# Performance work log

Measured on AMD Instinct MI355X. Metric: run time of the kernel, lower is better.

Reference implementation:

```python
"""One inference step of a hybrid diffusion / flow-matching backbone (4 trunk layers).

Every layer: sandwich-normed, adaLN-modulated macaron SwiGLU half-step FFN -> parallel head-group
token mixing (A: 2-D neighbourhood attention 8 heads, B: FNet Fourier mixing 4 channel groups,
C: chunked gMLP spatial gating 4 head groups) sharing one combined input projection and one output
projection -> second macaron SwiGLU half-step FFN.

Group (i) context pass: x_prompt (BATCH, SEQ, D_MODEL) runs the context path (modulated by c_ctx,
context reads only context). Group (ii) denoising step: x_sample (DEC_BATCH, DEC_SEQ, D_MODEL) latent
grid tokens (GRID_W columns, DEC_SEQ // GRID_W rows) modulated by c (DEC_BATCH, D_MODEL), attending to
cached context keys/values for PAST_LEN context tokens.

Inputs (cache): cache_k, cache_v (DEC_BATCH, DEPTH, PAST_LEN, N_HEADS_A, HEAD_DIM).
Returns the tuple
  (y_prompt (BATCH, SEQ, D_MODEL),
   y_sample (DEC_BATCH, DEC_SEQ, D_MODEL),
   new_k (BATCH, DEPTH, SEQ, N_HEADS_A, HEAD_DIM),
   new_v (BATCH, DEPTH, SEQ, N_HEADS_A, HEAD_DIM)).
"""
import jax, jax.numpy as jnp
from jax import lax
import numpy as np

D_MODEL = 1024
BATCH = 16
SEQ = 256
DEPTH = 4
DEC_BATCH = 4
DEC_SEQ = 1024
PAST_LEN = 256

GRID_W = 64
HEAD_DIM = 64
WIDTH_A = D_MODEL // 2
N_HEADS_A = WIDTH_A // HEAD_DIM
WIDTH_B = D_MODEL // 4
N_GROUPS_B = 4
GROUP_B = WIDTH_B // N_GROUPS_B
WIDTH_C = D_MODEL // 4
N_GROUPS_C = 4
GROUP_C = WIDTH_C // N_GROUPS_C
CHUNK = 128
MIX_WIDTH = WIDTH_A + WIDTH_B + WIDTH_C
PROJ_WIDTH = 3 * WIDTH_A + WIDTH_B + 2 * WIDTH_C
WIN_ROWS_MAX = 8
WIN_COLS = 16
D_FF = ((8 * D_MODEL // 3 + 127) // 128) * 128
N_SUB = 3
EPS = 1e-6
NEG = -1e30


def rmsnorm(x, g):
    xf = x.astype(jnp.float32)
    y = xf * lax.rsqrt(jnp.mean(xf * xf, axis=-1, keepdims=True) + EPS)
    return (y * g.astype(jnp.float32)).astype(x.dtype)


def modulate(x, g, shift, scale):
    return rmsnorm(x, g) * (1 + scale) + shift


def swiglu(h, w_in, w_out):
    gate, up = jnp.split(h @ w_in, 2, axis=-1)
    return (jax.nn.silu(gate) * up) @ w_out


def context_attention(q, k, v):
    B, S, H, Dh = q.shape
    s = jnp.einsum('bqhd,bkhd->bhqk', q, k).astype(jnp.float32) * (Dh ** -0.5)
    p = jax.nn.softmax(s, axis=-1).astype(v.dtype)
    return jnp.einsum('bhqk,bkhd->bqhd', p, v).reshape(B, S, H * Dh)


def neighbourhood_attention(q, k, v, ck, cv, rpb):
    B, N, H, Dh = q.shape
    rows = N // GRID_W
    wr = min(WIN_ROWS_MAX, rows)
    r = np.arange(rows)
    row_start = np.clip(r - wr // 2, 0, rows - wr)
    row_idx = row_start[:, None] + np.arange(wr)[None, :]
    j = np.arange(GRID_W)
    col_start = np.clip(j - WIN_COLS // 2, 0, GRID_W - WIN_COLS)
    col_mask = (j[None, :] >= col_start[:, None]) & (j[None, :] < col_start[:, None] + WIN_COLS)
    row_off = row_idx - r[:, None] + WIN_ROWS_MAX - 1
    col_off = np.clip(j[None, :] - j[:, None] + WIN_COLS - 1, 0, 2 * WIN_COLS - 2)
    bias = rpb[:, row_off[:, None, :, None], col_off[None, :, None, :]]

    qg = q.reshape(B, rows, GRID_W, H, Dh)
    kg = k.reshape(B, rows, GRID_W, H, Dh)[:, row_idx]
    vg = v.reshape(B, rows, GRID_W, H, Dh)[:, row_idx]
    scale = Dh ** -0.5
    s_loc = jnp.einsum('brqhd,brakhd->bhrqak', qg, kg).astype(jnp.float32) * scale + bias.astype(jnp.float32)[None]
    s_loc = jnp.where(col_mask[None, None, None, :, None, :], s_loc, NEG)
    s_ctx = jnp.einsum('brqhd,bchd->bhrqc', qg, ck).astype(jnp.float32) * scale
    L = wr * GRID_W
    s = jnp.concatenate([s_loc.reshape(B, H, rows, GRID_W, L), s_ctx], axis=-1)
    p = jax.nn.softmax(s, axis=-1).astype(v.dtype)
    p_loc = p[..., :L].reshape(B, H, rows, GRID_W, wr, GRID_W)
    p_ctx = p[..., L:]
    o = jnp.einsum('bhrqak,brakhd->brqhd', p_loc, vg) + jnp.einsum('bhrqc,bchd->brqhd', p_ctx, cv)
    return o.reshape(B, N, H * Dh)


def fourier_mix(f):
    B, N, _ = f.shape
    fg = f.reshape(B, N, N_GROUPS_B, GROUP_B).astype(jnp.float32)
    out = jnp.fft.fftn(fg, axes=(1, 3), norm='ortho').real
    return out.reshape(B, N, WIDTH_B).astype(f.dtype)


def gmlp_mix(z, gn, ws, gb):
    B, N, _ = z.shape
    u, v = jnp.split(jax.nn.gelu(z), 2, axis=-1)
    shp = (B, N // CHUNK, CHUNK, N_GROUPS_C, GROUP_C)
    u = u.reshape(shp)
    vf = v.reshape(shp).astype(jnp.float32)
    mu = jnp.mean(vf, axis=-1, keepdims=True)
    var = jnp.mean(jnp.square(vf - mu), axis=-1, keepdims=True)
    vn = ((vf - mu) * lax.rsqrt(var + EPS) * gn.astype(jnp.float32)).astype(z.dtype)
    sp = jnp.einsum('gpq,bnqgc->bnpgc', ws, vn) + gb.T[:, :, None]
    return (u * sp).reshape(B, N, WIDTH_C)


def trunk_layer(x, mod, npre, npost, fw_in, fw_out, w_in, w_out, gn, ws, gb, attn_fn):
    B, N, _ = x.shape
    h = modulate(x, npre[0], mod[:, :, 0], mod[:, :, 1])
    x = x + 0.5 * mod[:, :, 2] * rmsnorm(swiglu(h, fw_in[0], fw_out[0]), npost[0])

    h = modulate(x, npre[1], mod[:, :, 3], mod[:, :, 4])
    z = h @ w_in
    q, k, v, f, g = jnp.split(z, [WIDTH_A, 2 * WIDTH_A, 3 * WIDTH_A, 3 * WIDTH_A + WIDTH_B], axis=-1)
    q = q.reshape(B, N, N_HEADS_A, HEAD_DIM)
    k = k.reshape(B, N, N_HEADS_A, HEAD_DIM)
    v = v.reshape(B, N, N_HEADS_A, HEAD_DIM)
    o = jnp.concatenate([attn_fn(q, k, v), fourier_mix(f), gmlp_mix(g, gn, ws, gb)], axis=-1)
    x = x + mod[:, :, 5] * rmsnorm(o @ w_out, npost[1])

    h = modulate(x, npre[2], mod[:, :, 6], mod[:, :, 7])
    x = x + 0.5 * mod[:, :, 8] * rmsnorm(swiglu(h, fw_in[1], fw_out[1]), npost[2])
    return x, k, v


def setup_inputs(seed: int = 0) -> dict:
    key = jax.random.key(seed)
    ks = jax.random.split(key, 20)
    nrm = jax.random.normal
    f32 = jnp.float32
    return {
        'x_prompt': nrm(ks[0], (BATCH, SEQ, D_MODEL), f32),
        'x_sample': nrm(ks[1], (DEC_BATCH, DEC_SEQ, D_MODEL), f32),
        'cache_k': nrm(ks[2], (DEC_BATCH, DEPTH, PAST_LEN, N_HEADS_A, HEAD_DIM), f32),
        'cache_v': nrm(ks[3], (DEC_BATCH, DEPTH, PAST_LEN, N_HEADS_A, HEAD_DIM), f32),
        'c': nrm(ks[4], (DEC_BATCH, D_MODEL), f32),
        'c_ctx': nrm(ks[5], (D_MODEL,), f32),
        'ada_w': nrm(ks[6], (DEPTH, D_MODEL, 3 * N_SUB * D_MODEL), f32) * (0.5 * D_MODEL ** -0.5),
        'ada_b': nrm(ks[7], (DEPTH, 3 * N_SUB * D_MODEL), f32) * 0.02,
        'norm_pre': 1.0 + 0.01 * nrm(ks[8], (DEPTH, N_SUB, D_MODEL), f32),
        'norm_post': 1.0 + 0.01 * nrm(ks[9], (DEPTH, N_SUB, D_MODEL), f32),
        'ffn_w_in': nrm(ks[10], (DEPTH, 2, D_MODEL, 2 * D_FF), f32) * D_MODEL ** -0.5,
        'ffn_w_out': nrm(ks[11], (DEPTH, 2, D_FF, D_MODEL), f32) * D_FF ** -0.5,
        'w_in': nrm(ks[12], (DEPTH, D_MODEL, PROJ_WIDTH), f32) * D_MODEL ** -0.5,
        'w_out': nrm(ks[13], (DEPTH, MIX_WIDTH, D_MODEL), f32) * MIX_WIDTH ** -0.5,
        'rpb': nrm(ks[14], (DEPTH, N_HEADS_A, 2 * WIN_ROWS_MAX - 1, 2 * WIN_COLS - 1), f32) * 0.1,
        'gmlp_norm': 1.0 + 0.01 * nrm(ks[15], (DEPTH, N_GROUPS_C, GROUP_C), f32),
        'gmlp_w': nrm(ks[16], (DEPTH, N_GROUPS_C, CHUNK, CHUNK), f32) * CHUNK ** -0.5,
        'gmlp_b': 1.0 + 0.01 * nrm(ks[17], (DEPTH, N_GROUPS_C, CHUNK), f32),
    }


def reference(x_prompt, x_sample, cache_k, cache_v, c, c_ctx, ada_w, ada_b, norm_pre, norm_post,
              ffn_w_in, ffn_w_out, w_in, w_out, rpb, gmlp_norm, gmlp_w, gmlp_b):
    xp = x_prompt
    xs = x_sample
    new_ks = []
    new_vs = []
    for l in range(DEPTH):
        mod_ctx = (jax.nn.silu(c_ctx) @ ada_w[l] + ada_b[l]).reshape(1, 1, 3 * N_SUB, D_MODEL)
        mod_lat = (jax.nn.silu(c) @ ada_w[l] + ada_b[l]).reshape(-1, 1, 3 * N_SUB, D_MODEL)
        xp, k_l, v_l = trunk_layer(xp, mod_ctx, norm_pre[l], norm_post[l], ffn_w_in[l], ffn_w_out[l],
                                   w_in[l], w_out[l], gmlp_norm[l], gmlp_w[l], gmlp_b[l],
                                   context_attention)
        new_ks.append(k_l)
        new_vs.append(v_l)
        ck = cache_k[:, l]
        cv = cache_v[:, l]
        rp = rpb[l]
        xs, _, _ = trunk_layer(xs, mod_lat, norm_pre[l], norm_post[l], ffn_w_in[l], ffn_w_out[l],
                               w_in[l], w_out[l], gmlp_norm[l], gmlp_w[l], gmlp_b[l],
                               lambda q, k, v: neighbourhood_attention(q, k, v, ck, cv, rp))
    new_k = jnp.stack(new_ks, axis=1)
    new_v = jnp.stack(new_vs, axis=1)
    return (xp, xs, new_k, new_v)
```

## Files before the change

### kernel.hip

```cpp
#include <hip/hip_runtime.h>
#include <hip/hip_cooperative_groups.h>
#include <cstdio>
#include <cstdint>
namespace cg = cooperative_groups;

#define LAS __attribute__((address_space(3)))
typedef unsigned short bf16_t;
typedef short bf16x8 __attribute__((ext_vector_type(8)));
typedef float f32x4 __attribute__((ext_vector_type(4)));
typedef unsigned u32x4 __attribute__((ext_vector_type(4)));
typedef unsigned u32x2 __attribute__((ext_vector_type(2)));

constexpr int DM = 1024, MTOK = 8192, MPR = 4096, FF = 2816, NFI = 2 * FF, NMI = 2560, NLAYER = 4;
constexpr int NWAVES = 8, NTHR = 512;
constexpr int LDS_BYTES = 147456;
constexpr float EPS = 1e-6f;

constexpr size_t MiB = 1u << 20;
constexpr size_t WS_CTL = 0, CTL_BYTES = 65536;
constexpr size_t WS_MOD = 1 * MiB;
constexpr size_t WS_DFTS = 2 * MiB;
constexpr size_t WS_DFTP = 6 * MiB;
constexpr size_t WS_CK = 7 * MiB;
constexpr size_t WS_CVT = 11 * MiB;
// ... 130 lines not shown
                    for (int n = 0; n < 2; ++n) acc[a][b][m][n] = (f32x4){0.f, 0.f, 0.f, 0.f};
        cur = nxt; cA = nA; cB = nB; ++ui;
        if constexpr (ALIGN_EPI) { if (wr == 1) PG8_BAR; }
    }
    PG8_WAIT_V(0);
    if constexpr (!ALIGN_EPI) { if (wr == 0) PG8_BAR; }
    PG8_BAR;
#undef PG8_SA
#undef PG8_SB
#undef PG8_STAGE
#undef PG8_LDA
#undef PG8_LDB
#undef PG8_MMA
#undef PG8_WAIT_V
#undef PG8_WAIT_L
#undef PG8_BAR
#undef PG8_SCHED
}
}

__device__ __forceinline__ float silu_f(float v) { return v * __builtin_amdgcn_rcpf(1.f + __expf(-v)); }
__device__ __forceinline__ float gelu_tanh_f(float v) { const float u = 0.7978845608f * (v + 0.044715f * v * v * v); const float t = __expf(2.f * u); const float th = 1.f - 2.f * __builtin_amdgcn_rcpf(t + 1.f); return 0.5f * v * (1.f + th); }

struct EpiSwiglu {
    static constexpr bool PERM = true;
    unsigned char* ws;
    __device__ __forceinline__ void operator()(const f32x4 (&acc)[2][2][4][2], const pg8::Unit& u, int wr, int wc, int fr, int fq) const {
        bf16_t* A2 = (bf16_t*)(ws + WS_A2);
        const int row0 = u.pm * 256 + wr * 64 + fr, col0 = u.pn * 128 + wc * 32 + 8 * fq;
#pragma unroll
        for (int ai = 0; ai < 2; ++ai)
#pragma unroll
            for (int m = 0; m < 4; ++m) {
                const f32x4 g0 = acc[ai][0][m][0], g1 = acc[ai][0][m][1], u0 = acc[ai][1][m][0], u1 = acc[ai][1][m][1];
                u32x4 w;
                w.x = cvt_pk_bf16(silu_f(g0[0]) * u0[0], silu_f(g0[1]) * u0[1]); w.y = cvt_pk_bf16(silu_f(g0[2]) * u0[2], silu_f(g0[3]) * u0[3]);
                w.z = cvt_pk_bf16(silu_f(g1[0]) * u1[0], silu_f(g1[1]) * u1[1]); w.w = cvt_pk_bf16(silu_f(g1[2]) * u1[2], silu_f(g1[3]) * u1[3]);
                *(u32x4*)(A2 + (size_t)(row0 + ai * 128 + m * 16) * FF + col0) = w;
            }
    }
};
struct EpiF32 {
    static constexpr bool PERM = true;
    unsigned char* ws;
    __device__ __forceinline__ void operator()(const f32x4 (&acc)[2][2][4][2], const pg8::Unit& u, int wr, int wc, int fr, int fq) const {
        bf16_t* base = (bf16_t*)(ws + WS_Y) + (size_t)u.ks * MTOK * DM + (size_t)(u.pm * 256 + wr * 64 + fr) * DM + u.pn * 256 + wc * 32 + 8 * fq;
#pragma unroll
        for (int ai = 0; ai < 2; ++ai)
#pragma unroll
            for (int m = 0; m < 4; ++m)
#pragma unroll
                for (int bj = 0; bj < 2; ++bj) { const f32x4 v0 = acc[ai][bj][m][0], v1 = acc[ai][bj][m][1];
                    u32x4 w; w.x = cvt_pk_bf16(v0[0], v0[1]); w.y = cvt_pk_bf16(v0[2], v0[3]); w.z = cvt_pk_bf16(v1[0], v1[1]); w.w = cvt_pk_bf16(v1[2], v1[3]);
                    *(u32x4*)(base + (size_t)(ai * 128 + m * 16) * DM + bj * 128) = w; }
    }
};
struct EpiMixIn {
    static constexpr bool PERM = true;
    unsigned char* ws; float* out; int l;
    __device__ __forceinline__ void operator()(const f32x4 (&acc)[2][2][4][2], const pg8::Unit& u, int wr, int wc, int fr, int fq) const {
        bf16_t* Qb = (bf16_t*)(ws + WS_Q); bf16_t* Kb = (bf16_t*)(ws + WS_K); bf16_t* VT = (bf16_t*)(ws + WS_VT); bf16_t* TT = (bf16_t*)(ws + WS_TT); bf16_t* Gb = (bf16_t*)(ws + WS_G);
        float* newk = out + (size_t)MTOK * DM; float* newv = newk + (size_t)16 * 4 * 256 * 512;
        const int pn = u.pn;
        const bool prompt = u.pm < 16;
#pragma unroll
        for (int ai = 0; ai < 2; ++ai)
#pragma unroll
            for (int m = 0; m < 4; ++m) {
                const int row = u.pm * 256 + ai * 128 + wr * 64 + m * 16 + fr;
                const int bb = prompt ? (row >> 8) : ((row - MPR) >> 10), tt = prompt ? (row & 255) : ((row - MPR) & 1023);
#pragma unroll
                for (int bj = 0; bj < 2; ++bj) {
                    const int ct = bj * 128 + wc * 32 + 8 * fq;
                    f32x4 v0 = acc[ai][bj][m][0], v1 = acc[ai][bj][m][1];
                    if (pn < 2) {
                        v0 = v0 * 0.125f; v1 = v1 * 0.125f; u32x4 w; w.x = cvt_pk_bf16(v0[0], v0[1]); w.y = cvt_pk_bf16(v0[2], v0[3]); w.z = cvt_pk_bf16(v1[0], v1[1]); w.w = cvt_pk_bf16(v1[2], v1[3]);
                        *(u32x4*)(Qb + (size_t)row * 512 + pn * 256 + ct) = w;
                    } else if (pn < 4) {
                        const int c0 = (pn - 2) * 256 + ct;
                        u32x4 w; w.x = cvt_pk_bf16(v0[0], v0[1]); w.y = cvt_pk_bf16(v0[2], v0[3]); w.z = cvt_pk_bf16(v1[0], v1[1]); w.w = cvt_pk_bf16(v1[2], v1[3]);
                        { const int hd = c0 >> 6, dd = c0 & 63;
                          bf16_t* kd = prompt ? Kb + ((size_t)((bb * 8 + hd) * 256 + tt)) * 64 + dd : Kb + 2097152 + ((size_t)((bb * 8 + hd) * 1024 + tt)) * 64 + dd;
                          *(u32x4*)kd = w; }
                        if (prompt) { float* o = newk + ((size_t)(bb * 4 + l) * 256 + tt) * 512 + c0; *(f32x4*)o = v0; *(f32x4*)(o + 4) = v1; }
                    } else if (pn < 6) {
                        const int c0 = (pn - 4) * 256 + ct;
                        if (prompt) { float* o = newv + ((size_t)(bb * 4 + l) * 256 + tt) * 512 + c0; *(f32x4*)o = v0; *(f32x4*)(o + 4) = v1; }
                        const int hd = c0 >> 6, dd = c0 & 63;
                        bf16_t* vt = prompt ? VT + ((size_t)((bb * 8 + hd) * 8 + (tt >> 5))) * 2048 + dd * 32 + (tt & 31) : VT + 2097152 + ((size_t)((bb * 8 + hd) * 16 + (tt >> 6))) * 4096 + dd * 64 + (tt & 63);
                        const size_t vp = prompt ? 32 : 64;
#pragma unroll
                        for (int i = 0; i < 4; ++i) { vt[(size_t)i * vp] = (bf16_t)(cvt_pk_bf16(v0[i], v0[i]) & 0xffffu); vt[(size_t)(i + 4) * vp] = (bf16_t)(cvt_pk_bf16(v1[i], v1[i]) & 0xffffu); }
                    } else if (pn < 8) {
                        const int half = pn - 6;
                        bf16_t* t = prompt ? TT + ((size_t)(bb * 256 + ct) * 512 + half * 256 + tt) : TT + 2097152 + ((size_t)(bb * 256 + ct) * 2048 + half * 1024 + tt);
                        const size_t tp = prompt ? 512 : 2048;
#pragma unroll
                        for (int i = 0; i < 4; ++i) { t[(size_t)i * tp] = (bf16_t)(cvt_pk_bf16(v0[i], v0[i]) & 0xffffu); t[(size_t)(i + 4) * tp] = (bf16_t)(cvt_pk_bf16(v1[i], v1[i]) & 0xffffu); }
                    } else {
                        u32x4 w; w.x = cvt_pk_bf16(gelu_tanh_f(v0[0]), gelu_tanh_f(v0[1])); w.y = cvt_pk_bf16(gelu_tanh_f(v0[2]), gelu_tanh_f(v0[3]));
                        w.z = cvt_pk_bf16(gelu_tanh_f(v1[0]), gelu_tanh_f(v1[1])); w.w = cvt_pk_bf16(gelu_tanh_f(v1[2]), gelu_tanh_f(v1[3]));
                        *(u32x4*)(Gb + (size_t)row * 512 + (pn - 8) * 256 + ct) = w;
                    }
                }
            }
    }
};
struct EpiFourier {
    static constexpr bool PERM = true;
    unsigned char* ws; int row0, rpb_;
    __device__ __forceinline__ void operator()(const f32x4 (&acc)[2][2][4][2], const pg8::Unit& u, int wr, int wc, int fr, int fq) const {
        bf16_t* O = (bf16_t*)(ws + WS_O);
        const int rowb = row0 + u.pn * rpb_ + u.pm * 256 + wr * 64 + fr;
#pragma unroll
        for (int ai = 0; ai < 2; ++ai)
#pragma unroll
            for (int m = 0; m < 4; ++m)
#pragma unroll
                for (int bj = 0; bj < 2; ++bj) {
                    const f32x4 v0 = acc[ai][bj][m][0], v1 = acc[ai][bj][m][1];
                    u32x4 w; w.x = cvt_pk_bf16(v0[0], v0[1]); w.y = cvt_pk_bf16(v0[2], v0[3]); w.z = cvt_pk_bf16(v1[0], v1[1]); w.w = cvt_pk_bf16(v1[2], v1[3]);
                    *(u32x4*)(O + (size_t)(rowb + ai * 128 + m * 16) * DM + 512 + bj * 128 + wc * 32 + 8 * fq) = w;
                }
    }
};

__device__ __forceinline__ void transpose_item(const float* W, int ldw, int k0, int n0, bf16_t* WT, int ldt, int drow0, LAS float* scr, int lane) {
    float v[32];
    const float* src = W + (size_t)(k0 + (lane >> 5)) * ldw + n0 + (lane & 31);
#pragma unroll
    for (int i = 0; i < 32; ++i) v[i] = __builtin_nontemporal_load(src + (size_t)(2 * i) * ldw);
#pragma unroll
    for (int i = 0; i < 32; ++i) scr[(2 * i + (lane >> 5)) * 33 + (lane & 31)] = v[i];
    LDS_WAIT(); asm volatile("" ::: "memory");
    const int c = lane & 7;
#pragma unroll
    for (int j = 0; j < 4; ++j) { const int n = (lane >> 3) + 8 * j; const LAS float* s = scr + (8 * c) * 33 + n;
        u32x4 o; o.x = cvt_pk_bf16(s[0 * 33], s[1 * 33]); o.y = cvt_pk_bf16(s[2 * 33], s[3 * 33]); o.z = cvt_pk_bf16(s[4 * 33], s[5 * 33]); o.w = cvt_pk_bf16(s[6 * 33], s[7 * 33]);
        *(u32x4*)(WT + (size_t)(drow0 + n) * ldt + k0 + 8 * c) = o; }
    LDS_WAIT(); asm volatile("" ::: "memory");
}

__device__ __forceinline__ void mod_items(const Params& p, LAS unsigned char* lds, int l, int first, int stride) {
    const int tid = opaque_tid(), lane = tid & 63, wave = __builtin_amdgcn_readfirstlane(tid >> 6);
    if (first >= 64) return;
    LAS float* sc = (LAS float*)lds;
    LAS float* red = (LAS float*)(lds + 20480);
    {   float cv[10];
#pragma unroll
        for (int j = 0; j < 10; ++j) { const int i = tid + j * NTHR, mi = i >> 10, k = i & 1023; cv[j] = mi == 0 ? p.c_ctx[k] : p.c[(mi - 1) * 1024 + k]; }
#pragma unroll
        for (int j = 0; j < 10; ++j) sc[tid + j * NTHR] = cv[j] * __builtin_amdgcn_rcpf(1.f + __expf(-cv[j]));
    }
    __syncthreads();
    float* part = (float*)(p.ws + WS_Y);
    for (int item = first; item < 64; item += stride) {
        const int cs = item >> 2, kq = item & 3, n0 = cs * 576, kbase = kq * 256 + wave * 32;
        const int ln = lane < 36 ? lane : 35;
        const float* wp = p.ada_w + ((size_t)l * 1024 + kbase) * 9216 + n0 + ln * 4;
        float sv[5];
#pragma unroll
        for (int mi = 0; mi < 5; ++mi) sv[mi] = sc[mi * 1024 + kbase + (lane & 31)];
        f32x4 acc[4][5];
#pragma unroll
        for (int st = 0; st < 4; ++st)
#pragma unroll
            for (int mi = 0; mi < 5; ++mi) acc[st][mi] = (f32x4){0.f, 0.f, 0.f, 0.f};
#pragma unroll 1
        for (int rb = 0; rb < 32; rb += 4) {
            f32x4 w[4][4];
#pragma unroll
            for (int r = 0; r < 4; ++r)
#pragma unroll
                for (int st = 0; st < 4; ++st) w[r][st] = __builtin_nontemporal_load((const f32x4*)(wp + (size_t)(rb + r) * 9216 + st * 144));
#pragma unroll
            for (int r = 0; r < 4; ++r)
#pragma unroll
                for (int mi = 0; mi < 5; ++mi) { const float sm = __builtin_bit_cast(float, __builtin_amdgcn_readlane(__builtin_bit_cast(int, sv[mi]), rb + r));
#pragma unroll
                    for (int st = 0; st < 4; ++st) acc[st][mi] += w[r][st] * sm; }
        }
        if (lane < 36) {
#pragma unroll
            for (int st = 0; st < 4; ++st)
#pragma unroll
                for (int mi = 0; mi < 5; ++mi) *(LAS f32x4*)(red + (wave * 5 + mi) * 576 + st * 144 + lane * 4) = acc[st][mi];
        }
        __syncthreads();
        for (int o = tid; o < 2880; o += NTHR) { const int mi = o / 576, cc = o % 576; float sum = 0.f;
#pragma unroll
            for (int w = 0; w < 8; ++w) sum += red[(w * 5 + mi) * 576 + cc];
            const int n = n0 + cc; part[(size_t)kq * (NLAYER * 5 * 9216) + (size_t)(l * 5 + mi) * 9216 + n] = sum; }
        __syncthreads();
    }
}

__device__ __forceinline__ void fwi0_items(const Params& p, LAS unsigned char* lds, int l, int sfx, int first, int stride) {
    const int tid = opaque_tid(), lane = tid & 63, wave = __builtin_amdgcn_readfirstlane(tid >> 6);
    LAS float* scr = (LAS float*)(lds + wave * 8704);
    unsigned char* wl = p.ws + WS_W + (size_t)l * W_LAYER;
    constexpr int NIT = 16 * 176 + 44 * 32;
    const int f0 = first + wave; if (f0 >= NIT) return;
    const int nmine = (NIT - 1 - f0) / stride + 1;
#define FW_DEC(j_, S_, LDW_, D_, LDT_) do { int r_ = f0 + (j_) * stride; \
        if (r_ < 16 * 176) { const int kb_ = r_ / 176, n0_ = (r_ % 176) * 32; \
            const int drow_ = n0_ < FF ? (n0_ >> 7) * 256 + (n0_ & 127) : ((n0_ - FF) >> 7) * 256 + 128 + ((n0_ - FF) & 127); \
            S_ = p.ffn_w_in + (size_t)(l * 2 + sfx) * 1024 * NFI + (size_t)(kb_ * 64 + (lane >> 5)) * NFI + n0_ + (lane & 31); LDW_ = NFI; \
            D_ = (bf16_t*)(wl + W_FWI + sfx * SZ_FWI) + (size_t)drow_ * 1024 + kb_ * 64; LDT_ = 1024; } \
        else { r_ -= 16 * 176; const int kb_ = r_ / 32, nb_ = r_ % 32; \
            S_ = p.ffn_w_out + (size_t)(l * 2 + sfx) * FF * 1024 + (size_t)(kb_ * 64 + (lane >> 5)) * 1024 + nb_ * 32 + (lane & 31); LDW_ = 1024; \
            D_ = (bf16_t*)(wl + W_FWO + sfx * SZ_FWO) + (size_t)(nb_ * 32) * FF + kb_ * 64; LDT_ = FF; } } while (0)
#define FW_LOAD(S_, LDW_, V) do { _Pragma("unroll") for (int i = 0; i < 32; ++i) V[i] = __builtin_nontemporal_load((S_) + (size_t)(2 * i) * (LDW_)); } while (0)
#define FW_STORE(D_, LDT_, V) do { _Pragma("unroll") for (int i = 0; i < 32; ++i) scr[(2 * i + (lane >> 5)) * 33 + (lane & 31)] = V[i]; \
        LDS_WAIT(); asm volatile("" ::: "memory"); const int c_ = lane & 7; \
        _Pragma("unroll") for (int j_ = 0; j_ < 4; ++j_) { const int n_ = (lane >> 3) + 8 * j_; const LAS float* q_ = scr + (8 * c_) * 33 + n_; \
            u32x4 o_; o_.x = cvt_pk_bf16(q_[0 * 33], q_[1 * 33]); o_.y = cvt_pk_bf16(q_[2 * 33], q_[3 * 33]); o_.z = cvt_pk_bf16(q_[4 * 33], q_[5 * 33]); o_.w = cvt_pk_bf16(q_[6 * 33], q_[7 * 33]); \
            *(u32x4*)((D_) + (size_t)n_ * (LDT_) + 8 * c_) = o_; } \
        LDS_WAIT(); asm volatile("" ::: "memory"); } while (0)
    const float* sA; bf16_t* dA; int wA_, tA_; const float* sB; bf16_t* dB; int wB_, tB_; float va[32], vb[32];
    FW_DEC(0, sA, wA_, dA, tA_); FW_LOAD(sA, wA_, va);
#pragma unroll 1
    for (int j = 0; j < nmine; j += 2) {
        FW_DEC(min(j + 1, nmine - 1), sB, wB_, dB, tB_); FW_LOAD(sB, wB_, vb);
        FW_STORE(dA, tA_, va);
        FW_DEC(min(j + 2, nmine - 1), sA, wA_, dA, tA_); FW_LOAD(sA, wA_, va);
        if (j + 1 < nmine) FW_STORE(dB, tB_, vb);
    }
#undef FW_DEC
#undef FW_LOAD
#undef FW_STORE
}

__device__ __forceinline__ void prologue(const Params& p, LAS unsigned char* lds, int G) {
    const int tid = opaque_tid(), lane = tid & 63, wave = __builtin_amdgcn_readfirstlane(tid >> 6);
    const int bx = blockIdx.x;
    unsigned char* ws = p.ws;
    mod_items(p, lds, bx >> 6, bx & 63, 64);
    LAS float* tabc = (LAS float*)(lds + 73728); LAS float* tabs = (LAS float*)(lds + 90112);
    for (int i = tid; i < 4096; i += NTHR) { const int j = ((i >> 6) * (i & 63)) & 63; tabc[i] = cospif((float)j * (1.f / 32.f)) * 0.125f; tabs[i] = sinpif((float)j * (1.f / 32.f)) * 0.125f; }
    __syncthreads();
    const int gw = bx * NWAVES + wave, NGW = G * NWAVES;
    LAS float* scr = (LAS float*)(lds + wave * 8704);
    for (int it = gw; it < NLAYER * 64 * 8; it += NGW) {
        const int l = it >> 9, r = (it >> 3) & 63, cq = it & 7;
        unsigned char* wl = ws + WS_W + (size_t)l * W_LAYER;
        const int kb = r >> 2, g = r & 3, k = kb * 64 + lane;
        const float* src = p.w_in + ((size_t)l * 1024 + k) * 2304 + 1536 + g * 64;
        f32x4 w[16];
#pragma unroll
        for (int i = 0; i < 16; ++i) w[i] = *(const f32x4*)(src + 4 * i);
        bf16_t* d1 = (bf16_t*)(wl + W_WIN) + (size_t)(1536 + g * 64) * 1024 + k; bf16_t* d2 = d1 + (size_t)256 * 1024;
        for (int cp = cq * 8; cp < cq * 8 + 8; ++cp) {
            float t1 = 0.f, t2 = 0.f;
#pragma unroll
            for (int c4 = 0; c4 < 16; ++c4) { const f32x4 tc = *(const LAS f32x4*)(tabc + cp * 64 + 4 * c4), ts = *(const LAS f32x4*)(tabs + cp * 64 + 4 * c4); const f32x4 wv = w[c4];
                t1 += (wv[0] * tc[0] + wv[1] * tc[1]) + (wv[2] * tc[2] + wv[3] * tc[3]); t2 += (wv[0] * ts[0] + wv[1] * ts[1]) + (wv[2] * ts[2] + wv[3] * ts[3]); }
            d1[(size_t)cp * 1024] = (bf16_t)(cvt_pk_bf16(t1, t1) & 0xffffu); d2[(size_t)cp * 1024] = (bf16_t)(cvt_pk_bf16(t2, t2) & 0xffffu);
        }
    }
    constexpr int I_FWI = 16 * 176, I_FWO = 44 * 32, I_QKV = 16 * 48, I_G = 16 * 16, I_WO = 16 * 32;
    constexpr int I_REST = 2 * I_FWO + I_QKV + I_G + I_WO, I_REST3 = I_QKV + I_G + I_WO, I_L0 = I_FWI + I_FWO + I_REST3, I_ALL = I_L0 + 3 * I_REST3;
#define TR_DECODE(it_, SRC, LDW, DST, LDT) do { int r_ = (it_), l_ = 0; \
        if (r_ >= I_L0) { r_ -= I_L0; l_ = 1 + r_ / I_REST3; r_ = r_ % I_REST3 + 2 * I_FWI + 2 * I_FWO; } \
        else if (r_ >= I_FWI + I_FWO) r_ += I_FWI + I_FWO; else if (r_ >= I_FWI) r_ += I_FWI; \
        unsigned char* wl_ = ws + WS_W + (size_t)l_ * W_LAYER; \
        if (r_ < 2 * I_FWI) { const int s_ = r_ / I_FWI; r_ %= I_FWI; const int kb_ = r_ / 176, n0_ = (r_ % 176) * 32; \
            const int drow_ = n0_ < FF ? (n0_ >> 7) * 256 + (n0_ & 127) : ((n0_ - FF) >> 7) * 256 + 128 + ((n0_ - FF) & 127); \
            SRC = p.ffn_w_in + (size_t)(l_ * 2 + s_) * 1024 * NFI + (size_t)(kb_ * 64) * NFI + n0_; LDW = NFI; DST = (bf16_t*)(wl_ + W_FWI + s_ * SZ_FWI) + (size_t)drow_ * 1024 + kb_ * 64; LDT = 1024; } \
        else { r_ -= 2 * I_FWI; \
          if (r_ < 2 * I_FWO) { const int s_ = r_ / I_FWO; r_ %= I_FWO; const int kb_ = r_ / 32, nb_ = r_ % 32; \
            SRC = p.ffn_w_out + (size_t)(l_ * 2 + s_) * FF * 1024 + (size_t)(kb_ * 64) * 1024 + nb_ * 32; LDW = 1024; DST = (bf16_t*)(wl_ + W_FWO + s_ * SZ_FWO) + (size_t)(nb_ * 32) * FF + kb_ * 64; LDT = FF; } \
          else { r_ -= 2 * I_FWO; \
            if (r_ < I_QKV) { const int kb_ = r_ / 48, nb_ = r_ % 48; SRC = p.w_in + (size_t)l_ * 1024 * 2304 + (size_t)(kb_ * 64) * 2304 + nb_ * 32; LDW = 2304; DST = (bf16_t*)(wl_ + W_WIN) + (size_t)(nb_ * 32) * 1024 + kb_ * 64; LDT = 1024; } \
            else { r_ -= I_QKV; \
              if (r_ < I_G) { const int kb_ = r_ / 16, nb_ = r_ % 16; SRC = p.w_in + (size_t)l_ * 1024 * 2304 + (size_t)(kb_ * 64) * 2304 + 1792 + nb_ * 32; LDW = 2304; DST = (bf16_t*)(wl_ + W_WIN) + (size_t)(2048 + nb_ * 32) * 1024 + kb_ * 64; LDT = 1024; } \
              else { r_ -= I_G; const int kb_ = r_ / 32, nb_ = r_ % 32; SRC = p.w_out + (size_t)l_ * 1024 * 1024 + (size_t)(kb_ * 64) * 1024 + nb_ * 32; LDW = 1024; DST = (bf16_t*)(wl_ + W_WOUT) + (size_t)(nb_ * 32) * 1024 + kb_ * 64; LDT = 1024; } } } } } while (0)
#define TR_LOAD(SRC, LDW, V) do { const float* s_ = (SRC) + (size_t)(lane >> 5) * (LDW) + (lane & 31); _Pragma("unroll") for (int i = 0; i < 32; ++i) V[i] = __builtin_nontemporal_load(s_ + (size_t)(2 * i) * (LDW)); } while (0)
#define TR_STORE(DST, LDT, V) do { _Pragma("unroll") for (int i = 0; i < 32; ++i) scr[(2 * i + (lane >> 5)) * 33 + (lane & 31)] = V[i]; \
        LDS_WAIT(); asm volatile("" ::: "memory"); const int c_ = lane & 7; \
// ... 275 lines not shown
        __builtin_amdgcn_s_sleep(1);
        if ((++sp & 255u) == 0u) { if (xb_ld(&bar[XB_TMO])) break; if (sp > XB_SPIN_CAP) { atomicAdd(&bar[XB_TMO], 1u); break; } }
    }
    nloc = mine > 0u ? mine : 1u; nx = cnt > 0u ? cnt : 1u;
}
__device__ __forceinline__ void xcd_barrier(unsigned* bar, volatile LAS unsigned* st) {
    asm volatile("s_waitcnt vmcnt(0)" ::: "memory");
    __syncthreads();
    if (opaque_tid() == 0) {
        __builtin_amdgcn_s_waitcnt(0);
        const unsigned x = xb_xcc_id();
        unsigned nloc = st[0], nx = st[1];
        if (nloc == 0u) { xcd_barrier_complete(bar, x, nloc, nx); st[0] = nloc; st[1] = nx; }
        const unsigned old = xb_add(&bar[XB_XSUB(x)], 1u);
        const unsigned gen = old / nloc;
        if (old + 1u == (gen + 1u) * nloc) {
            __builtin_amdgcn_fence(__ATOMIC_RELEASE, "agent");
            asm volatile("s_waitcnt vmcnt(0)" ::: "memory");
            const unsigned og = xb_add(&bar[XB_TOP], 1u);
            const unsigned tg = og / nx;
            if (og + 1u == (tg + 1u) * nx) xb_add(&bar[XB_TOPGEN], 1u);
            else XB_SPIN(xb_ld(&bar[XB_TOPGEN]) == tg, bar);
            __builtin_amdgcn_fence(__ATOMIC_ACQUIRE, "agent");
            xb_add(&bar[XB_XGEN(x)], 1u);
            asm volatile("s_waitcnt vmcnt(0)" ::: "memory");
        } else {
            XB_SPIN(xb_ld(&bar[XB_XGEN(x)]) == gen, bar);
            __builtin_amdgcn_fence(__ATOMIC_ACQUIRE, "agent");
            asm volatile("s_waitcnt vmcnt(0)" ::: "memory");
        }
    }
    __syncthreads();
}
constexpr int CW_BAR = 4096;
constexpr int LDS_BARW = 147200;

#ifndef PROBE_SYNC
#define PROBE_SYNC 0
#endif
#ifndef PROBE_MIX
#define PROBE_MIX 0
#endif
#ifndef PROBE_PRO
#define PROBE_PRO 0
#endif
#ifndef PROBE_NORM
#define PROBE_NORM 0
#endif
#ifndef PROBE_G
#define PROBE_G 0
#endif
#define XSYNC() xcd_barrier((unsigned*)(pp->ws + WS_CTL) + CW_BAR, (volatile LAS unsigned*)(lds + LDS_BARW))
#define GSYNC() do { LAUNDER(pp); XSYNC(); if (PROBE_SYNC) { LAUNDER(pp); XSYNC(); } } while (0)
#if defined(__HIP_DEVICE_COMPILE__)
typedef const __attribute__((address_space(4))) Params* PP;
#else
typedef const Params* PP;
#endif
#define LAUNDER(pp) asm volatile("" : "+s"(pp) :: "memory")
#define LOADP(pp) (*(const Params*)(pp))

__device__ __forceinline__ void norm_step(PP pp, int l, int sub, bool dummy = false) {
    const Params p = *pp;
    const int G = gridDim.x;
    const float* mod = (const float*)(p.ws + WS_MOD);
    if (sub == 0) { const int lp = l > 0 ? l - 1 : 0;
        norm_phase(p, G, l == 0, l > 0, true, 0.5f, dummy, mod + (size_t)lp * 5 * 9216 + 8 * 1024, p.norm_post + (lp * 3 + 2) * DM, mod + (size_t)l * 5 * 9216, p.norm_pre + (l * 3 + 0) * DM); }
    else if (sub == 1) norm_phase(p, G, false, true, true, 0.5f, dummy, mod + (size_t)l * 5 * 9216 + 2 * 1024, p.norm_post + (l * 3 + 0) * DM, mod + (size_t)l * 5 * 9216 + 3 * 1024, p.norm_pre + (l * 3 + 1) * DM);
    else if (sub == 2) norm_phase(p, G, false, true, true, 1.0f, dummy, mod + (size_t)l * 5 * 9216 + 5 * 1024, p.norm_post + (l * 3 + 1) * DM, mod + (size_t)l * 5 * 9216 + 6 * 1024, p.norm_pre + (l * 3 + 2) * DM);
    else norm_phase(p, G, false, true, false, 0.5f, dummy, mod + (size_t)3 * 5 * 9216 + 8 * 1024, p.norm_post + (3 * 3 + 2) * DM, mod, p.norm_pre);
}

__global__ void __launch_bounds__(NTHR, 2) fwd_kernel(Params p_unused) {
    extern __shared__ __attribute__((aligned(16))) unsigned char lds_raw[];
    LAS unsigned char* lds = (LAS unsigned char*)lds_raw;
    cg::grid_group grid = cg::this_grid();
    PP pp = (PP)__builtin_amdgcn_kernarg_segment_ptr();
    LAUNDER(pp);
    if (threadIdx.x == 0) { ((volatile LAS unsigned*)(lds + LDS_BARW))[0] = 0u; ((volatile LAS unsigned*)(lds + LDS_BARW))[1] = 0u;
        (void)xb_add((unsigned*)(pp->ws + WS_CTL) + CW_BAR + XB_XCNT(xb_xcc_id()), 1u); }
    __syncthreads();
    { const Params p = *pp; prologue(p, lds, gridDim.x); }
    if (PROBE_PRO) { GSYNC(); LAUNDER(pp); const Params p = *pp; prologue(p, lds, gridDim.x); }
    GSYNC();
    {
        LAUNDER(pp); const Params p = *pp; const int gt = opaque_bx() * NTHR + opaque_tid(), NGT = gridDim.x * NTHR;
        const f32x4* part = (const f32x4*)(p.ws + WS_Y); f32x4* mod4 = (f32x4*)(p.ws + WS_MOD);
        constexpr int NQ = NLAYER * 5 * 9216 / 4;
        for (int e = gt; e < NQ; e += NGT) { const int l = e / (5 * 2304), n4 = e % 2304;
            mod4[e] = ((part[e] + part[NQ + e]) + (part[2 * NQ + e] + part[3 * NQ + e])) + *(const f32x4*)(p.ada_b + l * 9216 + n4 * 4); }
    }
    GSYNC();
    if (gridDim.y == 0xFFFFu) grid.sync();

#pragma unroll 1
    for (int l = 0; l < NLAYER; ++l) {
        LAUNDER(pp);
        if (PROBE_NORM) { norm_step(pp, l, 0, true); LAUNDER(pp); }
        norm_step(pp, l, 0);
        GSYNC();
#pragma unroll 1
        for (int s = 0; s < 2; ++s) {
            LAUNDER(pp);
#pragma unroll 1
            for (int rep = 0; rep <= ((PROBE_G & 1) ? 1 : 0); ++rep) {
                LAUNDER(pp);
                unsigned char* ws = pp->ws; const unsigned char* wl = ws + WS_W + (size_t)l * W_LAYER;
                pg8::Gemm g{(const bf16_t*)(ws + WS_H), (const bf16_t*)(wl + W_FWI + s * SZ_FWI)}; pg8::StaticOrder S; S.init(MTOK / 256, NFI / 256, 1, gridDim.x, opaque_bx());
                EpiSwiglu E{ws};
                pg8::gemm_phase<DM, DM, DM, EpiSwiglu, pg8::StaticOrder>(lds, g, S, E);
                if (rep == 0 && opaque_bx() >= 192 && (s == 0 || l + 1 < NLAYER)) {
                    LAUNDER(pp); const Params p = *pp;
                    fwi0_items(p, lds, s == 0 ? l : l + 1, s == 0 ? 1 : 0, (opaque_bx() - 192) * NWAVES, 64 * NWAVES);
                }
            }
            GSYNC();
            LAUNDER(pp);
#pragma unroll 1
            for (int rep = 0; rep <= ((PROBE_G & 2) ? 1 : 0); ++rep) {
                LAUNDER(pp);
                unsigned char* ws = pp->ws; const unsigned char* wl = ws + WS_W + (size_t)l * W_LAYER;
                pg8::Gemm g{(const bf16_t*)(ws + WS_A2), (const bf16_t*)(wl + W_FWO + s * SZ_FWO)}; pg8::StaticOrder S; S.init(MTOK / 256, DM / 256, 2, gridDim.x, opaque_bx());
                EpiF32 E{ws};
                pg8::gemm_phase<FF, FF, FF / 2, EpiF32, pg8::StaticOrder>(lds, g, S, E);
            }
            GSYNC();
            if (s == 1) break;
            LAUNDER(pp);
            if (PROBE_NORM) { norm_step(pp, l, 1, true); LAUNDER(pp); }
            norm_step(pp, l, 1);
            GSYNC();
            LAUNDER(pp);
            {
                LAUNDER(pp);
                unsigned char* ws = pp->ws; const unsigned char* wl = ws + WS_W + (size_t)l * W_LAYER;
                pg8::Gemm g{(const bf16_t*)(ws + WS_H), (const bf16_t*)(wl + W_WIN)}; pg8::StaticOrder S; S.init(MTOK / 256, 8, 1, gridDim.x, opaque_bx());
                EpiMixIn E{ws, pp->out, l};
                pg8::gemm_phase<DM, DM, DM, EpiMixIn, pg8::StaticOrder>(lds, g, S, E);
            }
            GSYNC();
            LAUNDER(pp);
            {
                unsigned char* ws = pp->ws; const unsigned char* wl = ws + WS_W + (size_t)l * W_LAYER;
                const int bx = opaque_bx();
                const int tid_ = opaque_tid(); const int lane = tid_ & 63, wave = __builtin_amdgcn_readfirstlane(tid_ >> 6);
                LAS unsigned* wcnt = (LAS unsigned*)(lds + LDS_BARW + 16);
                if (bx < 64) {
                    {   pg8::Gemm g{(const bf16_t*)(ws + WS_H), (const bf16_t*)(wl + W_WIN)}; pg8::SubsetOrder S{0, 32, 64, bx, 8};
                        EpiMixIn E{ws, pp->out, l};
                        pg8::gemm_phase<DM, DM, DM, EpiMixIn, pg8::SubsetOrder>(lds, g, S, E); }
                    LAUNDER(pp);
                    unsigned* tcnt = (unsigned*)(pp->ws + WS_CTL) + 2048 + 64 * l;
                    asm volatile("s_waitcnt vmcnt(0)" ::: "memory"); __syncthreads();
                    if (tid_ == 0) { __builtin_amdgcn_fence(__ATOMIC_RELEASE, "agent"); asm volatile("s_waitcnt vmcnt(0)" ::: "memory"); (void)xb_add(tcnt, 1u);
                        unsigned sp = 0u; while (xb_ld(tcnt) < 64u) { __builtin_amdgcn_s_sleep(2); if (++sp > (1u << 22)) break; }
                        __builtin_amdgcn_fence(__ATOMIC_ACQUIRE, "agent"); asm volatile("s_waitcnt vmcnt(0)" ::: "memory"); *wcnt = 0u; }
                    __syncthreads();
                    for (;;) {
                        unsigned n = 0; if (lane == 0) n = __hip_atomic_fetch_add(wcnt, 1u, __ATOMIC_RELAXED, __HIP_MEMORY_SCOPE_WORKGROUP); n = __builtin_amdgcn_readfirstlane(n);
                        if (n >= 8u) break;
                        LAUNDER(pp);
                        gmlp_wave_unit(bx * 4 + (int)(n >> 1), (int)(n & 1u), l, pp->ws, pp->gmlp_norm, pp->gmlp_b, lds + wave * 17408, lane);
                    }
                } else if (bx < 96) {
                    {   pg8::Gemm g{(const bf16_t*)(ws + WS_DFTS), (const bf16_t*)(ws + WS_TT) + 2097152}; pg8::SubsetOrder S{64, 4, 16, bx, 0};
                        EpiFourier E{ws, MPR, 1024};
                        pg8::gemm_phase<2048, 2048, 2048, EpiFourier, pg8::SubsetOrder>(lds, g, S, E); }
                    LAUNDER(pp); ws = pp->ws;
                    {   pg8::Gemm g{(const bf16_t*)(ws + WS_DFTP), (const bf16_t*)(ws + WS_TT)}; pg8::SubsetOrder S{80, 1, 16, bx, 0};
                        EpiFourier E{ws, 0, 256};
                        pg8::gemm_phase<512, 512, 512, EpiFourier, pg8::SubsetOrder>(lds, g, S, E); }
                }
                __syncthreads();
                if (tid_ == 0) *wcnt = 0u;
// ... 61 lines not shown
```

Before: 1.945 ms.

## Reduce adaLN modulation GEMV in-block and drop the extra grid sync pass

The adaLN modulation GEMV work items now each own a full 144-column slice across all 1024 inputs, split across 8 waves and reduced in LDS. The result is written with the bias added straight into the modulation buffer. This removes the split-K partial buffer and the separate grid-wide reduction pass plus one grid barrier in the prologue. Each item now streams more rows per wave with scalar LDS broadcasts in place of readlane, which may change the latency profile of the weight loads. The new_k/new_v fp32 output stores also become nontemporal.

```diff
diff --git a/kernel.hip b/kernel.hip
--- a/kernel.hip
+++ b/kernel.hip
@@ -236,10 +236,10 @@
                         { const int hd = c0 >> 6, dd = c0 & 63;
                           bf16_t* kd = prompt ? Kb + ((size_t)((bb * 8 + hd) * 256 + tt)) * 64 + dd : Kb + 2097152 + ((size_t)((bb * 8 + hd) * 1024 + tt)) * 64 + dd;
                           *(u32x4*)kd = w; }
-                        if (prompt) { float* o = newk + ((size_t)(bb * 4 + l) * 256 + tt) * 512 + c0; *(f32x4*)o = v0; *(f32x4*)(o + 4) = v1; }
+                        if (prompt) { float* o = newk + ((size_t)(bb * 4 + l) * 256 + tt) * 512 + c0; __builtin_nontemporal_store(v0, (f32x4*)o); __builtin_nontemporal_store(v1, (f32x4*)(o + 4)); }
                     } else if (pn < 6) {
                         const int c0 = (pn - 4) * 256 + ct;
-                        if (prompt) { float* o = newv + ((size_t)(bb * 4 + l) * 256 + tt) * 512 + c0; *(f32x4*)o = v0; *(f32x4*)(o + 4) = v1; }
+                        if (prompt) { float* o = newv + ((size_t)(bb * 4 + l) * 256 + tt) * 512 + c0; __builtin_nontemporal_store(v0, (f32x4*)o); __builtin_nontemporal_store(v1, (f32x4*)(o + 4)); }
                         const int hd = c0 >> 6, dd = c0 & 63;
                         bf16_t* vt = prompt ? VT + ((size_t)((bb * 8 + hd) * 8 + (tt >> 5))) * 2048 + dd * 32 + (tt & 31) : VT + 2097152 + ((size_t)((bb * 8 + hd) * 16 + (tt >> 6))) * 4096 + dd * 64 + (tt & 63);
                         const size_t vp = prompt ? 32 : 64;
@@ -300,55 +300,28 @@
     if (first >= 64) return;
     LAS float* sc = (LAS float*)lds;
     LAS float* red = (LAS float*)(lds + 20480);
-    {   float cv[10];
-#pragma unroll
-        for (int j = 0; j < 10; ++j) { const int i = tid + j * NTHR, mi = i >> 10, k = i & 1023; cv[j] = mi == 0 ? p.c_ctx[k] : p.c[(mi - 1) * 1024 + k]; }
-#pragma unroll
-        for (int j = 0; j < 10; ++j) sc[tid + j * NTHR] = cv[j] * __builtin_amdgcn_rcpf(1.f + __expf(-cv[j]));
-    }
+    for (int i = tid; i < 5 * 1024; i += NTHR) { const int mi = i >> 10, k = i & 1023; const float v = mi == 0 ? p.c_ctx[k] : p.c[(mi - 1) * 1024 + k]; sc[i] = v / (1.f + __expf(-v)); }
     __syncthreads();
-    float* part = (float*)(p.ws + WS_Y);
+    float* mod = (float*)(p.ws + WS_MOD);
     for (int item = first; item < 64; item += stride) {
-        const int cs = item >> 2, kq = item & 3, n0 = cs * 576, kbase = kq * 256 + wave * 32;
+        const int n0 = item * 144;
         const int ln = lane < 36 ? lane : 35;
-        const float* wp = p.ada_w + ((size_t)l * 1024 + kbase) * 9216 + n0 + ln * 4;
-        float sv[5];
-#pragma unroll
-        for (int mi = 0; mi < 5; ++mi) sv[mi] = sc[mi * 1024 + kbase + (lane & 31)];
-        f32x4 acc[4][5];
-#pragma unroll
-        for (int st = 0; st < 4; ++st)
-#pragma unroll
-            for (int mi = 0; mi < 5; ++mi) acc[st][mi] = (f32x4){0.f, 0.f, 0.f, 0.f};
-#pragma unroll 1
-        for (int rb = 0; rb < 32; rb += 4) {
-            f32x4 w[4][4];
-#pragma unroll
-            for (int r = 0; r < 4; ++r)
-#pragma unroll
-                for (int st = 0; st < 4; ++st) w[r][st] = __builtin_nontemporal_load((const f32x4*)(wp + (size_t)(rb + r) * 9216 + st * 144));
-#pragma unroll
-            for (int r = 0; r < 4; ++r)
-#pragma unroll
-                for (int mi = 0; mi < 5; ++mi) { const float sm = __builtin_bit_cast(float, __builtin_amdgcn_readlane(__builtin_bit_cast(int, sv[mi]), rb + r));
-#pragma unroll
-                    for (int st = 0; st < 4; ++st) acc[st][mi] += w[r][st] * sm; }
-        }
+        const float* wp = p.ada_w + ((size_t)l * 1024 + wave * 128) * 9216 + n0 + ln * 4;
+        f32x4 a0 = {0.f, 0.f, 0.f, 0.f}, a1 = a0, a2 = a0, a3 = a0, a4 = a0;
+#pragma unroll 16
+        for (int k = 0; k < 128; ++k) { const f32x4 w = __builtin_nontemporal_load((const f32x4*)(wp + (size_t)k * 9216)); const int kk = wave * 128 + k;
+            a0 += w * sc[kk]; a1 += w * sc[1024 + kk]; a2 += w * sc[2048 + kk]; a3 += w * sc[3072 + kk]; a4 += w * sc[4096 + kk]; }
         if (lane < 36) {
-#pragma unroll
-            for (int st = 0; st < 4; ++st)
-#pragma unroll
-                for (int mi = 0; mi < 5; ++mi) *(LAS f32x4*)(red + (wave * 5 + mi) * 576 + st * 144 + lane * 4) = acc[st][mi];
-        }
+            *(LAS f32x4*)(red + (wave * 5 + 0) * 144 + lane * 4) = a0; *(LAS f32x4*)(red + (wave * 5 + 1) * 144 + lane * 4) = a1; *(LAS f32x4*)(red + (wave * 5 + 2) * 144 + lane * 4) = a2;
+            *(LAS f32x4*)(red + (wave * 5 + 3) * 144 + lane * 4) = a3; *(LAS f32x4*)(red + (wave * 5 + 4) * 144 + lane * 4) = a4; }
         __syncthreads();
-        for (int o = tid; o < 2880; o += NTHR) { const int mi = o / 576, cc = o % 576; float sum = 0.f;
-#pragma unroll
-            for (int w = 0; w < 8; ++w) sum += red[(w * 5 + mi) * 576 + cc];
-            const int n = n0 + cc; part[(size_t)kq * (NLAYER * 5 * 9216) + (size_t)(l * 5 + mi) * 9216 + n] = sum; }
+        for (int o = tid; o < 720; o += NTHR) { const int mi = o / 144, cc = o % 144; float sum = 0.f;
+#pragma unroll
+            for (int w = 0; w < 8; ++w) sum += red[(w * 5 + mi) * 144 + cc];
+            const int n = n0 + cc; mod[(size_t)(l * 5 + mi) * 9216 + n] = sum + p.ada_b[l * 9216 + n]; }
         __syncthreads();
     }
 }
-
 __device__ __forceinline__ void fwi0_items(const Params& p, LAS unsigned char* lds, int l, int sfx, int first, int stride) {
     const int tid = opaque_tid(), lane = tid & 63, wave = __builtin_amdgcn_readfirstlane(tid >> 6);
     LAS float* scr = (LAS float*)(lds + wave * 8704);
@@ -790,14 +763,6 @@
     __syncthreads();
     { const Params p = *pp; prologue(p, lds, gridDim.x); }
     if (PROBE_PRO) { GSYNC(); LAUNDER(pp); const Params p = *pp; prologue(p, lds, gridDim.x); }
-    GSYNC();
-    {
-        LAUNDER(pp); const Params p = *pp; const int gt = opaque_bx() * NTHR + opaque_tid(), NGT = gridDim.x * NTHR;
-        const f32x4* part = (const f32x4*)(p.ws + WS_Y); f32x4* mod4 = (f32x4*)(p.ws + WS_MOD);
-        constexpr int NQ = NLAYER * 5 * 9216 / 4;
-        for (int e = gt; e < NQ; e += NGT) { const int l = e / (5 * 2304), n4 = e % 2304;
-            mod4[e] = ((part[e] + part[NQ + e]) + (part[2 * NQ + e] + part[3 * NQ + e])) + *(const f32x4*)(p.ada_b + l * 9216 + n4 * 4); }
-    }
     GSYNC();
     if (gridDim.y == 0xFFFFu) grid.sync();
 
```

New measurement: 1.925 ms. About the same (-1.0%).
